# Performance work log

Measured on AMD Instinct MI355X. Metric: run time of the kernel, lower is better.

## Reference

```python
"""Hybrid bidirectional encoder trunk: parallel mLSTM and retention branches merged by sigmoid gates, then a gated conv-FFN, with DeepNorm post-LayerNorm.

Inputs:  x_prompt (BATCH, SEQ, D_MODEL), x_sample (DEC_BATCH, DEC_SEQ, D_MODEL), per-layer weights stacked on a leading DEPTH axis.
Outputs: (y_prompt (BATCH, SEQ, D_MODEL), y_sample (DEC_BATCH, DEC_SEQ, D_MODEL)).
"""
import jax, jax.numpy as jnp
from jax import lax
import numpy as np

D_MODEL = 1024
BATCH = 32
SEQ = 2048
DEPTH = 2
DEC_BATCH = 8
DEC_SEQ = 4096

A_HEADS = 4
A_V = D_MODEL // A_HEADS
A_QK = A_V // 2
B_HEADS = 4
B_V = D_MODEL // B_HEADS
B_QK = D_MODEL // B_HEADS
D_FF = ((8 * D_MODEL // 3 + 127) // 128) * 128
CONV_W = 3
CHUNK = 128
ALPHA = (2 * DEPTH) ** 0.25
BETA = (8 * DEPTH) ** -0.25
LN_EPS = 1e-5
ROPE_BASE = 10000.0

A_QK_W = A_HEADS * A_QK
A_V_W = A_HEADS * A_V
A_GATE_W = 2 * 2 * A_HEADS
B_QK_W = B_HEADS * B_QK
B_V_W = B_HEADS * B_V
SPLITS = (A_QK_W, A_QK_W, A_V_W, A_V_W, A_GATE_W, B_QK_W, B_QK_W, B_V_W, B_V_W, D_MODEL, D_MODEL)
N_IN = sum(SPLITS)


def layer_norm(x, g, b):
    xf = x.astype(jnp.float32)
    mu = jnp.mean(xf, -1, keepdims=True)
    var = jnp.mean(jnp.square(xf - mu), -1, keepdims=True)
    return ((xf - mu) * lax.rsqrt(var + LN_EPS)).astype(x.dtype) * g + b


def head_norm(h, g, out_dtype):
    hf = h.astype(jnp.float32)
    mu = jnp.mean(hf, -1, keepdims=True)
    var = jnp.mean(jnp.square(hf - mu), -1, keepdims=True)
    y = (hf - mu) * lax.rsqrt(var + LN_EPS)
    return y.reshape(h.shape[0], h.shape[1], -1).astype(out_dtype) * g


def split_cols(u):
    idx = [int(v) for v in np.cumsum(SPLITS)[:-1]]
    return jnp.split(u, idx, axis=-1)


def to_heads(a, n_heads):
    b, s, _ = a.shape
    return a.reshape(b, s, n_heads, -1).transpose(0, 2, 1, 3)


def rope(t, cos, sin):
    c = cos[:, None, :]
    s = sin[:, None, :]
    t1, t2 = jnp.split(t, 2, axis=-1)
    return jnp.concatenate([t1 * c - t2 * s, t1 * s + t2 * c], axis=-1)


def to_chunks(a):
    b, h, s = a.shape[:3]
    return jnp.moveaxis(a.reshape(b, h, s // CHUNK, CHUNK, *a.shape[3:]), 2, 0)


def from_chunks(a):
    n, b, h, l, d = a.shape
    return jnp.moveaxis(a, 0, 2).reshape(b, h, n * l, d)


def mlstm_chunkwise(q, k, v, i_pre, logf):
    """One-direction mLSTM, chunkwise-parallel with running-max stabiliser.
    q,k (B,H,S,dk); v (B,H,S,dv); i_pre (exp input gate preact), logf (log sigmoid forget) (B,H,S) float32.
    h_t = (C_t q_t) / max(|n_t . q_t|, 1), states kept scaled by exp(-m)."""
    b, h, _, dk = q.shape
    dv = v.shape[-1]
    tri = jnp.tril(jnp.ones((CHUNK, CHUNK), dtype=bool))

    def step(carry, xs):
        C, nv, m = carry
        qb, kb, vb, ib, fb = xs
        cb = jnp.cumsum(fb, axis=-1)
        dmat = jnp.where(tri, cb[..., :, None] - cb[..., None, :] + ib[..., None, :], -jnp.inf)
        inter = cb + m[..., None]
        m_t = jnp.maximum(inter, jnp.max(dmat, axis=-1))
        w_inter = jnp.exp(inter - m_t)
        p = jnp.einsum('bhtd,bhsd->bhts', qb, kb) * jnp.exp(dmat - m_t[..., None])
        num = jnp.einsum('bhts,bhsv->bhtv', p, vb) + w_inter[..., None] * jnp.einsum('bhtd,bhdv->bhtv', qb, C)
        den = jnp.sum(p, axis=-1) + w_inter * jnp.einsum('bhtd,bhd->bht', qb, nv)
        h_out = num / jnp.maximum(jnp.abs(den), jnp.exp(-m_t))[..., None]
        c_last = cb[..., -1]
        g_s = c_last[..., None] - cb + ib
        m_new = jnp.maximum(c_last + m, jnp.max(g_s, axis=-1))
        w_s = jnp.exp(g_s - m_new[..., None])
        dec = jnp.exp(c_last + m - m_new)
        kw = kb * w_s[..., None]
        C = dec[..., None, None] * C + jnp.einsum('bhsd,bhsv->bhdv', kw, vb)
        nv = dec[..., None] * nv + jnp.sum(kw, axis=2)
        return (C, nv, m_new), h_out

    init = (jnp.zeros((b, h, dk, dv), jnp.float32), jnp.zeros((b, h, dk), jnp.float32),
            jnp.zeros((b, h), jnp.float32))
    _, hs = lax.scan(step, init, (to_chunks(q), to_chunks(k), to_chunks(v), to_chunks(i_pre), to_chunks(logf)))
    return from_chunks(hs)


def retention_chunkwise(q, k, v, lg):
    """One-direction retention, chunkwise-recurrent form, per-head decay gamma = exp(lg).
    q,k (B,H,S,dk); v (B,H,S,dv); lg (H,) float32, negative."""
    b, h, _, dk = q.shape
    dv = v.shape[-1]
    pos = jnp.arange(CHUNK, dtype=jnp.float32)
    diff = pos[:, None] - pos[None, :]
    dmat = jnp.where(diff >= 0, jnp.exp(lg[:, None, None] * jnp.maximum(diff, 0.0)), 0.0)
    w_inter = jnp.exp(lg[:, None] * (pos + 1.0))
    w_state = jnp.exp(lg[:, None] * (CHUNK - 1.0 - pos))
    chunk_dec = jnp.exp(lg * CHUNK)

    def step(R, xs):
        qb, kb, vb = xs
        a = jnp.einsum('bhtd,bhsd->bhts', qb, kb) * dmat
        o = jnp.einsum('bhts,bhsv->bhtv', a, vb) + w_inter[..., None] * jnp.einsum('bhtd,bhdv->bhtv', qb, R)
        R = chunk_dec[:, None, None] * R + jnp.einsum('bhsd,bhsv->bhdv', kb * w_state[..., None], vb)
        return R, o

    init = jnp.zeros((b, h, dk, dv), jnp.float32)
    _, os_ = lax.scan(step, init, (to_chunks(q), to_chunks(k), to_chunks(v)))
    return from_chunks(os_)


def flip_s(a):
    return jnp.flip(a, axis=2)


def encoder_layer(x, cos, sin, w_in, b_if, lg, g_a, g_b, w_o, ln1_g, ln1_b,
                  w_up, conv_w, conv_b, w_down, ln2_g, ln2_b):
    bsz, s, _ = x.shape
    dt = x.dtype
    u = jnp.einsum('bsd,dn->bsn', x, w_in)
    qa, ka, va, oa, gif, qb, kb, vb, gb, m_a, m_b = split_cols(u)

    qa = to_heads(qa, A_HEADS) * (A_QK ** -0.5)
    ka = to_heads(ka, A_HEADS)
    va = to_heads(va, A_HEADS)
    gif = gif.astype(jnp.float32).reshape(bsz, s, 2, 2, A_HEADS) + b_if.astype(jnp.float32)
    i_pre = jnp.transpose(gif[:, :, :, 0, :], (2, 0, 3, 1))
    logf = jnp.transpose(jax.nn.log_sigmoid(gif[:, :, :, 1, :]), (2, 0, 3, 1))
    h_f = mlstm_chunkwise(qa, ka, va, i_pre[0], logf[0])
    h_bw = flip_s(mlstm_chunkwise(flip_s(qa), flip_s(ka), flip_s(va), flip_s(i_pre[1]), flip_s(logf[1])))
    h_a = (h_f + h_bw).transpose(0, 2, 1, 3)
    h_a = h_a * jax.nn.sigmoid(oa.astype(jnp.float32)).reshape(bsz, s, A_HEADS, A_V)
    y_a = head_norm(h_a, g_a, dt)

    qb = rope(qb.reshape(bsz, s, B_HEADS, B_QK), cos, sin).transpose(0, 2, 1, 3)
    kb = (rope(kb.reshape(bsz, s, B_HEADS, B_QK), cos, sin) * (B_QK ** -0.5)).transpose(0, 2, 1, 3)
    vb = to_heads(vb, B_HEADS)
    lg = lg.astype(jnp.float32)
    r_f = retention_chunkwise(qb, kb, vb, lg[0])
    r_bw = flip_s(retention_chunkwise(flip_s(qb), flip_s(kb), flip_s(vb), lg[1]))
    y_b = head_norm((r_f + r_bw).transpose(0, 2, 1, 3), g_b, dt) * jax.nn.silu(gb)

    merged = jax.nn.sigmoid(m_a) * y_a + jax.nn.sigmoid(m_b) * y_b
    x = layer_norm(ALPHA * x + jnp.einsum('bsd,de->bse', merged, w_o), ln1_g, ln1_b)

    hu = jnp.einsum('bsd,df->bsf', x, w_up)
    hp = jnp.pad(hu, ((0, 0), (1, 1), (0, 0)))
    hc = conv_w[0] * hp[:, :-2] + conv_w[1] * hp[:, 1:-1] + conv_w[2] * hp[:, 2:] + conv_b
    val, gate = jnp.split(hc, 2, axis=-1)
    f = jax.nn.gelu(gate) * val
    x = layer_norm(ALPHA * x + jnp.einsum('bsf,fd->bsd', f, w_down), ln2_g, ln2_b)
    return x


def trunk(x, ln_in_g, ln_in_b, w_in, b_if, ret_log_decay, mlstm_norm_g, ret_norm_g, w_o,
          ln1_g, ln1_b, w_up, conv_w, conv_b, w_down, ln2_g, ln2_b):
    s = x.shape[1]
    inv_freq = ROPE_BASE ** (-jnp.arange(0, B_QK, 2, dtype=jnp.float32) / B_QK)
    ang = jnp.arange(s, dtype=jnp.float32)[:, None] * inv_freq[None, :]
    cos = jnp.cos(ang).astype(x.dtype)
    sin = jnp.sin(ang).astype(x.dtype)
    x = layer_norm(x, ln_in_g, ln_in_b)
    for l in range(DEPTH):
        x = encoder_layer(x, cos, sin, w_in[l], b_if[l], ret_log_decay[l], mlstm_norm_g[l], ret_norm_g[l],
                          w_o[l], ln1_g[l], ln1_b[l], w_up[l], conv_w[l], conv_b[l], w_down[l],
                          ln2_g[l], ln2_b[l])
    return x


def setup_inputs(seed: int = 0) -> dict:
    key = jax.random.key(seed)
    ks = jax.random.split(key, 24)
    f32 = jnp.float32

    def nrm(k, shape, scale):
        return jax.random.normal(k, shape, f32) * scale

    x_prompt = nrm(ks[0], (BATCH, SEQ, D_MODEL), 1.0)
    x_sample = nrm(ks[1], (DEC_BATCH, DEC_SEQ, D_MODEL), 1.0)
    ln_in_g = 1.0 + nrm(ks[2], (D_MODEL,), 0.02)
    ln_in_b = nrm(ks[3], (D_MODEL,), 0.02)
    w_in = nrm(ks[4], (DEPTH, D_MODEL, N_IN), D_MODEL ** -0.5)
    i_bias = nrm(ks[5], (DEPTH, 2, A_HEADS), 0.1)
    f_bias = jnp.linspace(3.0, 6.0, A_HEADS, dtype=f32) + nrm(ks[6], (DEPTH, 2, A_HEADS), 0.1)
    b_if = jnp.stack([i_bias, f_bias], axis=2)
    base = jnp.log1p(-(2.0 ** (-5.0 - jnp.arange(B_HEADS, dtype=f32))))
    ret_log_decay = base * jnp.exp(nrm(ks[7], (DEPTH, 2, B_HEADS), 0.1))
    mlstm_norm_g = 1.0 + nrm(ks[8], (DEPTH, A_V_W), 0.02)
    ret_norm_g = 1.0 + nrm(ks[9], (DEPTH, B_V_W), 0.02)
    w_o = nrm(ks[10], (DEPTH, D_MODEL, D_MODEL), BETA * D_MODEL ** -0.5)
    ln1_g = 1.0 + nrm(ks[11], (DEPTH, D_MODEL), 0.02)
    ln1_b = nrm(ks[12], (DEPTH, D_MODEL), 0.02)
    w_up = nrm(ks[13], (DEPTH, D_MODEL, 2 * D_FF), D_MODEL ** -0.5)
    conv_w = nrm(ks[14], (DEPTH, CONV_W, 2 * D_FF), CONV_W ** -0.5)
    conv_b = nrm(ks[15], (DEPTH, 2 * D_FF), 0.02)
    w_down = nrm(ks[16], (DEPTH, D_FF, D_MODEL), BETA * D_FF ** -0.5)
    ln2_g = 1.0 + nrm(ks[17], (DEPTH, D_MODEL), 0.02)
    ln2_b = nrm(ks[18], (DEPTH, D_MODEL), 0.02)
    return {"x_prompt": x_prompt, "x_sample": x_sample, "ln_in_g": ln_in_g, "ln_in_b": ln_in_b,
            "w_in": w_in, "b_if": b_if, "ret_log_decay": ret_log_decay, "mlstm_norm_g": mlstm_norm_g,
            "ret_norm_g": ret_norm_g, "w_o": w_o, "ln1_g": ln1_g, "ln1_b": ln1_b, "w_up": w_up,
            "conv_w": conv_w, "conv_b": conv_b, "w_down": w_down, "ln2_g": ln2_g, "ln2_b": ln2_b}


def reference(x_prompt, x_sample, ln_in_g, ln_in_b, w_in, b_if, ret_log_decay, mlstm_norm_g, ret_norm_g,
              w_o, ln1_g, ln1_b, w_up, conv_w, conv_b, w_down, ln2_g, ln2_b):
    y_prompt = trunk(x_prompt, ln_in_g, ln_in_b, w_in, b_if, ret_log_decay, mlstm_norm_g, ret_norm_g, w_o,
                     ln1_g, ln1_b, w_up, conv_w, conv_b, w_down, ln2_g, ln2_b)
    y_sample = trunk(x_sample, ln_in_g, ln_in_b, w_in, b_if, ret_log_decay, mlstm_norm_g, ret_norm_g, w_o,
                     ln1_g, ln1_b, w_up, conv_w, conv_b, w_down, ln2_g, ln2_b)
    return (y_prompt, y_sample)
```

## Files before the change

kernel.hip:

```cpp
#include <hip/hip_runtime.h>
#include <hip/hip_cooperative_groups.h>
#include <cstdio>
namespace cg = cooperative_groups;

#define LAS __attribute__((address_space(3)))
#define DI __device__ __forceinline__
typedef unsigned short bf16_t;
typedef short bf16x8 __attribute__((ext_vector_type(8)));
typedef float f32x4 __attribute__((ext_vector_type(4)));
typedef float f32x16 __attribute__((ext_vector_type(16)));
typedef unsigned u32x4 __attribute__((ext_vector_type(4)));
typedef unsigned u32x2 __attribute__((ext_vector_type(2)));

constexpr int DM = 1024, NIN = 9232, DFF = 2816, NUP = 5632;
constexpr int NNORM = 7168, NTR = 2048, NW = NNORM + NTR;
constexpr int TTOT = 98304, TPROMPT = 65536;
constexpr int LDS_BYTES = 151552 + 16;
constexpr float ALPHA = 1.41421356237f;
constexpr float LN_EPS = 1e-5f;

struct KArgs {
    const float* in[18];
    float* out; char* ws; unsigned* bar;
    int G; int pad;
// ... 276 lines not shown
        const int n = (int)(i % N), kc = (int)(i / N);
        const float* w = W + (size_t)(kc * 8) * N + n;
        float v[8];
#pragma unroll
        for (int j = 0; j < 8; ++j) v[j] = w[(size_t)j * N];
        u32x4 o; o.x = pk2(v[0], v[1]); o.y = pk2(v[2], v[3]); o.z = pk2(v[4], v[5]); o.w = pk2(v[6], v[7]);
        *(u32x4*)(WT + (size_t)n * K + kc * 8) = o;
    }
}
DI void phase_prep(const Params& p, int tid) {
    const long gtid = (long)blockIdx.x * 512 + tid, gsz = (long)gridDim.x * 512;
    for (long i = gtid; i < 2L * NW * 128; i += gsz) {
        const int n = (int)(i % NW), kc = (int)((i / NW) % 128), l = (int)(i / ((long)NW * 128));
        int src; float sc = 1.f;
        if (n < NNORM) {
            if (n < 1024) src = 3088 + n;
            else if (n < 2048) { src = 4112 + (n - 1024); sc = 0.0625f; }
            else if (n < 2560) { src = n - 2048; sc = 0.08838834764831845f; }
            else if (n < 3072) src = 512 + (n - 2560);
            else if (n < 4096) src = 2048 + (n - 3072);
            else if (n < 5120) src = 6160 + (n - 4096);
            else if (n < 6144) src = 7184 + (n - 5120);
            else src = 8208 + (n - 6144);
        } else {
            const int m = n - NNORM;
            if (m < 1024) src = 1024 + m;
            else src = 5136 + (m - 1024);
        }
        const float* w = p.w_in + (size_t)l * DM * NIN + (size_t)(kc * 8) * NIN + src;
        float v[8];
#pragma unroll
        for (int j = 0; j < 8; ++j) v[j] = w[(size_t)j * NIN] * sc;
        u32x4 o; o.x = pk2(v[0], v[1]); o.y = pk2(v[2], v[3]); o.z = pk2(v[4], v[5]); o.w = pk2(v[6], v[7]);
        *(u32x4*)(p.WinT + ((size_t)l * NW + n) * DM + kc * 8) = o;
    }
    for (int l = 0; l < 2; ++l) {
        transpose_cvt(p.w_o + (size_t)l * DM * DM, p.WoT + (size_t)l * DM * DM, DM, DM, tid);
        transpose_cvt(p.w_up + (size_t)l * DM * NUP, p.WupT + (size_t)l * NUP * DM, DM, NUP, tid);
        transpose_cvt(p.w_down + (size_t)l * DFF * DM, p.WdT + (size_t)l * DM * DFF, DFF, DM, tid);
    }
    for (long i = gtid; i < 2L * 16 * 1024; i += gsz) {
        const int k = (int)(i & 1023), gi = (int)((i >> 10) & 15), l = (int)(i >> 14);
        p.WgT[i] = (bf16_t)f2bf(p.w_in[(size_t)l * DM * NIN + (size_t)k * NIN + 3072 + gi]);
    }
    for (long i = gtid; i < 4096L * 128; i += gsz) {
        const int pos = (int)(i >> 7), j = (int)(i & 127);
        const double inv = pow(10000.0, -(double)j / 128.0);
        const double ang = (double)pos * inv;
        const float c = (float)cos(ang), s = (float)sin(ang);
        p.cosT[i] = c; p.sinT[i] = s;
    }
}

DI void phase_ln(const float* src, const float* g, const float* b, float* dstf, bf16_t* dstb, int ntok, int tid,
                 unsigned char* smem, const float* wg  , const float* bias16, float* gpre) {
    const int wid = tid >> 6, lane = tid & 63;
    float* WgT = (float*)smem;
    if (wg) {
        for (int idx = tid; idx < 4096; idx += 512) {
            const int k = idx >> 2, j4 = idx & 3;
            const f32x4 w = *(const f32x4*)(wg + (size_t)k * NIN + 3072 + j4 * 4);
#pragma unroll
            for (int jj = 0; jj < 4; ++jj) WgT[(j4 * 4 + jj) * 1024 + k] = w[jj];
        }
        __syncthreads();
    }
    const int rstride = gridDim.x * 8;
    f32x4 gvv[4], bvv[4];
#pragma unroll
    for (int q = 0; q < 4; ++q) { gvv[q] = *(const f32x4*)(g + q * 256 + lane * 4); bvv[q] = *(const f32x4*)(b + q * 256 + lane * 4); }
    f32x4 nx[4];
    {
        const int r0 = blockIdx.x * 8 + wid;
        if (r0 < ntok) {
#pragma unroll
            for (int q = 0; q < 4; ++q) nx[q] = *(const f32x4*)(src + (size_t)r0 * DM + q * 256 + lane * 4);
        }
    }
    for (int row = blockIdx.x * 8 + wid; row < ntok; row += rstride) {
        f32x4 v[4]; float s = 0.f;
#pragma unroll
        for (int q = 0; q < 4; ++q) { v[q] = nx[q]; s += v[q][0] + v[q][1] + v[q][2] + v[q][3]; }
        if (row + rstride < ntok) {
#pragma unroll
            for (int q = 0; q < 4; ++q) nx[q] = *(const f32x4*)(src + (size_t)(row + rstride) * DM + q * 256 + lane * 4);
        }
#pragma unroll
        for (int o = 32; o >= 1; o >>= 1) s += __shfl_xor(s, o);
        const float mu = s * (1.f / 1024.f);
        float ss = 0.f;
#pragma unroll
        for (int q = 0; q < 4; ++q) { v[q] = v[q] - mu; ss += v[q][0] * v[q][0] + v[q][1] * v[q][1] + v[q][2] * v[q][2] + v[q][3] * v[q][3]; }
#pragma unroll
        for (int o = 32; o >= 1; o >>= 1) ss += __shfl_xor(ss, o);
        const float rstd = rsqrtf(ss * (1.f / 1024.f) + LN_EPS);
#pragma unroll
        for (int q = 0; q < 4; ++q) {
            const f32x4 y = v[q] * rstd * gvv[q] + bvv[q];
            v[q] = y;
            if (dstf) *(f32x4*)(dstf + (size_t)row * DM + q * 256 + lane * 4) = y;
            u32x2 w; w.x = pk2(y[0], y[1]); w.y = pk2(y[2], y[3]);
            if (dstb) *(u32x2*)(dstb + (size_t)row * DM + q * 256 + lane * 4) = w;
        }
        if (wg) {
            float acc[16];
#pragma unroll
            for (int gi = 0; gi < 16; ++gi) {
                float a = 0.f;
#pragma unroll
                for (int q = 0; q < 4; ++q) { const f32x4 w = *(const f32x4*)(WgT + gi * 1024 + q * 256 + lane * 4); a += v[q][0] * w[0] + v[q][1] * w[1] + v[q][2] * w[2] + v[q][3] * w[3]; }
                acc[gi] = a;
            }
#pragma unroll
            for (int st = 0; st < 4; ++st) {
                const int half = 8 >> st; const bool up = (lane >> st) & 1;
#pragma unroll
                for (int i = 0; i < 8; ++i) if (i < half) {
                    const float send = up ? acc[i] : acc[i + half];
                    const float keep = up ? acc[i + half] : acc[i];
                    acc[i] = keep + __shfl_xor(send, 1 << st);
                }
            }
            float r = acc[0];
            r += __shfl_xor(r, 16); r += __shfl_xor(r, 32);
            const int gidx = ((lane & 1) << 3) | (((lane >> 1) & 1) << 2) | (((lane >> 2) & 1) << 1) | ((lane >> 3) & 1);
            if (lane < 16) gpre[(size_t)row * 16 + gidx] = r + bias16[gidx];
        }
    }
}

DI void phase_gscan(const Params& p, const float* gpre, int nchunks, int tid) {
    const int wid = tid >> 6, lane = tid & 63;
    const int tstride = gridDim.x * 8, ntask = nchunks * 8;
    float ni0 = 0.f, nf0 = 0.f, ni1 = 0.f, nf1 = 0.f;
#define GS_LOAD(task_) do { const int ch_ = (task_) >> 3, dir_ = ((task_) >> 2) & 1, head_ = (task_) & 3; \
        const int q0_ = dir_ ? 127 - 2 * lane : 2 * lane, q1_ = dir_ ? 126 - 2 * lane : 2 * lane + 1; \
        const float* r0_ = gpre + (size_t)(ch_ * 128 + q0_) * 16 + dir_ * 8 + head_; const float* r1_ = gpre + (size_t)(ch_ * 128 + q1_) * 16 + dir_ * 8 + head_; \
        ni0 = r0_[0]; nf0 = r0_[4]; ni1 = r1_[0]; nf1 = r1_[4]; } while (0)
    { const int t0 = blockIdx.x * 8 + wid; if (t0 < ntask) GS_LOAD(t0); }
// ... 128 lines not shown
                const float yb = hb[j + k] * rb * gbv[j + k] * (gb[j + k] * sigmoidf_(gb[j + k]));
                r[k] = sigmoidf_(ma[j + k]) * ya + sigmoidf_(mb[j + k]) * yb;
            }
            ow[j >> 1] = pk2(r[0], r[1]);
        }
        u32x4* op = (u32x4*)(p.merged + (size_t)row * DM + ch0);
        op[0] = (u32x4){ow[0], ow[1], ow[2], ow[3]}; op[1] = (u32x4){ow[4], ow[5], ow[6], ow[7]};
    }
}

DI float gelu_tanh(float x) {
    const float u = 0.7978845608028654f * (x + 0.044715f * x * x * x);
    const float e = __expf(2.f * u);
    const float th = 1.f - 2.f * frcp(e + 1.f);
    return 0.5f * x * (1.f + th);
}
DI void phase_conv(const Params& p, int layer, int ntok, int S, int tid) {
    const float* cw = p.conv_w + (size_t)layer * 3 * NUP; const float* cbias = p.conv_b + (size_t)layer * NUP;
    const int wid = tid >> 6, lane = tid & 63;
    constexpr int SEG = 16, NCW = 11;
    const int ntask = NCW * (ntok / SEG);
    for (int task = blockIdx.x * 8 + wid; task < ntask; task += gridDim.x * 8) {
        const int cwv = task % NCW, seg = task / NCW;
        const int c = (cwv * 64 + lane) * 4;
        const int t0 = seg * SEG, pos0 = t0 % S;
        const f32x4 wv0 = *(const f32x4*)(cw + c), wv1 = *(const f32x4*)(cw + NUP + c), wv2 = *(const f32x4*)(cw + 2 * NUP + c), bv = *(const f32x4*)(cbias + c);
        const f32x4 wg0 = *(const f32x4*)(cw + DFF + c), wg1 = *(const f32x4*)(cw + NUP + DFF + c), wg2 = *(const f32x4*)(cw + 2 * NUP + DFF + c), bg = *(const f32x4*)(cbias + DFF + c);
        const bf16_t* hv = p.hu + (size_t)t0 * NUP + c; const bf16_t* hg = hv + DFF;
        bf16_t* op = p.ff + (size_t)t0 * DFF + c;
        const u32x2 z = {0u, 0u};
        u32x2 rv[SEG + 2], rg[SEG + 2];
        rv[0] = pos0 > 0 ? *(const u32x2*)(hv - NUP) : z; rg[0] = pos0 > 0 ? *(const u32x2*)(hg - NUP) : z;
#pragma unroll
        for (int i = 0; i < SEG; ++i) { rv[i + 1] = *(const u32x2*)(hv + (size_t)i * NUP); rg[i + 1] = *(const u32x2*)(hg + (size_t)i * NUP); }
        { const bool hn = (pos0 + SEG - 1) < S - 1; rv[SEG + 1] = hn ? *(const u32x2*)(hv + (size_t)SEG * NUP) : z; rg[SEG + 1] = hn ? *(const u32x2*)(hg + (size_t)SEG * NUP) : z; }
#pragma unroll
        for (int i = 0; i < SEG; ++i) {
            const u32x2 pv = rv[i], cv = rv[i + 1], nv = rv[i + 2], pg = rg[i], cg = rg[i + 1], ng = rg[i + 2];
            const f32x4 pvf = {bflo(pv.x), bfhi(pv.x), bflo(pv.y), bfhi(pv.y)}, cvf = {bflo(cv.x), bfhi(cv.x), bflo(cv.y), bfhi(cv.y)}, nvf = {bflo(nv.x), bfhi(nv.x), bflo(nv.y), bfhi(nv.y)};
            const f32x4 pgf = {bflo(pg.x), bfhi(pg.x), bflo(pg.y), bfhi(pg.y)}, cgf = {bflo(cg.x), bfhi(cg.x), bflo(cg.y), bfhi(cg.y)}, ngf = {bflo(ng.x), bfhi(ng.x), bflo(ng.y), bfhi(ng.y)};
            const f32x4 val = wv0 * pvf + wv1 * cvf + wv2 * nvf + bv;
            const f32x4 gat = wg0 * pgf + wg1 * cgf + wg2 * ngf + bg;
            u32x2 o; o.x = pk2(gelu_tanh(gat[0]) * val[0], gelu_tanh(gat[1]) * val[1]); o.y = pk2(gelu_tanh(gat[2]) * val[2], gelu_tanh(gat[3]) * val[3]);
            *(u32x2*)(op + (size_t)i * DFF) = o;
        }
    }
}

#define BAR_LDS() do { asm volatile("s_waitcnt lgkmcnt(0)" ::: "memory"); __builtin_amdgcn_s_barrier(); asm volatile("" ::: "memory"); } while (0)
#define BAR_ALL() do { asm volatile("s_waitcnt vmcnt(0) lgkmcnt(0)" ::: "memory"); __builtin_amdgcn_s_barrier(); asm volatile("" ::: "memory"); } while (0)
template <int DK, bool ML>
DI void mixer_item(const int tid_in, unsigned char* smem, int S, int nch, int seq, int head, int dir, int split,
                   const bf16_t* Qg, const bf16_t* Kg, const bf16_t* KTg, const bf16_t* VTg, bf16_t* Hout, const float* gates, float lgv) {
    constexpr unsigned VTW_OFF = ML ? 98304u : 114688u;
    constexpr int KS = DK / 16, NST = DK / 128, NKP = DK * 16 / 512;
    int tid = tid_in; asm volatile("" : "+v"(tid));
    const int wid = __builtin_amdgcn_readfirstlane(tid >> 6), lane = tid & 63, l31 = lane & 31, hh = lane >> 5;
    const int vt = wid >> 2, tb = vt ? 7 - wid : wid;
#define MK_BASES(lo, to) \
    const unsigned l31x = ((lo) >> 4) & 31u, hhx = (lo) >> 9; \
    const unsigned a_ks = (unsigned)(vt * 2 * KS * 1024) + (lo); \
    const unsigned a_vt = (unsigned)(65536 + vt * 8 * 1024) + (lo); \
    const unsigned a_cs = (unsigned)(81920 + vt * KS * 1024) + (lo); \
    const unsigned a_ps = (unsigned)(114688 + tb * 8 * 1024) + (lo); \
    const unsigned a_psw = (unsigned)(114688 + (tb * 8 + vt * 4) * 1024) + l31x * 16 + 8 * hhx; \
    const unsigned a_csw = (unsigned)(81920 + (vt * KS + tb * 2) * 1024) + l31x * 16 + 8 * hhx; \
    const unsigned a_cp = (to); \
    const unsigned a_tv = (unsigned)(147456 + tb * 128) + l31x * 4; \
    const unsigned a_sv = (unsigned)(147456 + vt * 256) + 16 * hhx; \
    const unsigned a_hv = 147456u + hhx * 32; \
    const unsigned a_th = 147456u + ((to) >> 2);
    LAS unsigned char* const L = (LAS unsigned char*)smem;
#define LDSB(addr, off) (L + (addr) + (off))
#define LDG(T, base, off) (*(const T*)((const char*)(base) + (unsigned)(off)))
#define KDMA(Kptr, i) __builtin_amdgcn_global_load_lds((const unsigned*)((const char*)(Kptr) + (unsigned)(tofs + (i) * 8192)), (LAS unsigned*)(L + (unsigned)wid * 1024u + (i) * 8192), 16, 0, 0)
    {
        unsigned lo0 = lane * 16, to0 = tid * 16; asm volatile("" : "+v"(lo0), "+v"(to0));
        MK_BASES(lo0, to0)
        (void)a_ks; (void)a_vt; (void)a_cs; (void)a_ps; (void)a_psw; (void)a_csw; (void)a_tv; (void)a_sv; (void)a_hv;
        for (int i = 0; i < 64 * DK * 2 / 16 / 512; ++i) *(LAS u32x4*)LDSB(a_cp, 81920 + i * 8192) = (u32x4){0u, 0u, 0u, 0u};
        if (tid < 128) *(LAS float*)LDSB(a_th, 7 * 512) = 0.f;
        if (ML) {
#pragma unroll
            for (int i = 0; i < 3; ++i) {
                const unsigned ones = (i == 0 && (lo0 & (31u * 16u)) == 0u) ? 0x3F803F80u : 0u;
                *(LAS u32x4*)LDSB(a_cp, 32768 + i * 8192) = (u32x4){ones, ones, ones, ones};
            }
        }
    }
    f32x16 stC[NST];
    f32x16 stX;
#pragma unroll
    for (int r = 0; r < 16; ++r) stX[r] = 0.f;
#pragma unroll
    for (int i = 0; i < NST; ++i)
#pragma unroll
        for (int r = 0; r < 16; ++r) stC[i][r] = 0.f;
    float m = 0.f;
    const int last = dir ? 0 : 127;
    const int c0 = dir ? nch - 1 : 0;
    const size_t blk0 = ((size_t)seq * nch + c0) * 4 + head;
    bf16x8 qf[KS];
    u32x4 vtr[2];
    u32x4 kst[NKP];
    bf16x8 qfn[KS];
    float g_b = 0.f, g_pm = 0.f, g_cb = 0.f, g_pml = 0.f, g_cbl = 0.f;
    {
        unsigned lofs = lane * 16, tofs = tid * 16; asm volatile("" : "+v"(lofs), "+v"(tofs));
        const bf16_t* Kf = Kg + blk0 * (size_t)(128 * DK);
        if (ML) {
#pragma unroll
            for (int i = 0; i < NKP; ++i) kst[i] = LDG(u32x4, Kf, tofs + i * 8192);
        } else {
#pragma unroll
            for (int i = 0; i < NKP; ++i) KDMA(Kf, i);
        }
        const bf16_t* Qf = Qg + blk0 * (size_t)(128 * DK);
#pragma unroll
        for (int ks = 0; ks < KS; ++ks) qf[ks] = LDG(bf16x8, Qf + tb * KS * 512, lofs + ks * 1024);
        const bf16_t* VTf = VTg + blk0 * (size_t)(256 * 128) + split * (2 * 8 * 512);
#pragma unroll
        for (int i = 0; i < 2; ++i) vtr[i] = LDG(u32x4, VTf, tofs + i * 8192);
        if (ML) {
            const float* gp = gates + (((size_t)seq * nch + c0) * 2 + dir) * 4 * 384 + head * 384;
            g_pml = gp[128 + last]; g_cbl = gp[256 + last];
            if (tid < 128) { g_b = gp[tid]; g_pm = gp[128 + tid]; g_cb = gp[256 + tid]; }
        }
    }
    for (int ci = 0; ci < nch; ++ci) {
        const int c = dir ? nch - 1 - ci : ci;
        const bool has_next = ci + 1 < nch;
        unsigned lofs = lane * 16, tofs = tid * 16; asm volatile("" : "+v"(lofs), "+v"(tofs));
        float lgl = lgv; asm volatile("" : "+v"(lgl));
        const float rstep = ML ? 1.f : __expf(dir ? lgl : -lgl);
        MK_BASES(lofs, tofs)
        const int cn = dir ? c - 1 : c + 1;
        const size_t blk = ((size_t)seq * nch + c) * 4 + head;
        const size_t blkn = ((size_t)seq * nch + (has_next ? cn : c)) * 4 + head;
        const bf16_t* KTf = KTg + blk * (size_t)(DK * 128);
        const bf16_t* Kfn = Kg + blkn * (size_t)(128 * DK);
        if (ML) {
#pragma unroll
            for (int i = 0; i < NKP; ++i) *(LAS u32x4*)LDSB(a_cp, i * 8192) = kst[i];
        }
#pragma unroll
        for (int i = 0; i < 2; ++i) *(LAS u32x4*)LDSB(a_cp, 65536 + i * 8192) = vtr[i];
        float dec, m_new = 0.f;
        if (ML) {
            const float Ml = fmaxf(m, g_pml);
            dec = __expf(m - Ml); m_new = g_cbl + Ml;
            if (tid < 128) {
                const float M = fmaxf(m, g_pm);
                *(LAS float*)LDSB(a_th, 0) = g_b * 1.44269504089f; *(LAS float*)LDSB(a_th, 512) = M * 1.44269504089f; *(LAS float*)LDSB(a_th, 1024) = __expf(m - M);
                *(LAS float*)LDSB(a_th, 1536) = __expf(-g_cb - M); *(LAS float*)LDSB(a_th, 2048) = __expf(g_b - Ml); *(LAS float*)LDSB(a_th, 2560) = 0.f;
            }
        } else {
            dec = __expf(lgv * 128.f);
            if (ci == 0 && tid < 128) { *(LAS float*)LDSB(a_th, 1024) = __expf(lgv * (float)(dir ? (128 - tid) : (tid + 1))); *(LAS float*)LDSB(a_th, 2048) = __expf(lgv * (float)(dir ? tid : (127 - tid))); }
        }
        auto do_d0 = [&]() {
#pragma unroll
        for (int i = 0; i < 2; ++i) {
            const unsigned pidx = (unsigned)i * 512u + (tofs >> 4);
            const unsigned s0 = ((pidx >> 6) & 7u) * 16u + ((pidx >> 5) & 1u) * 8u;
            const u32x4 vv = *(const LAS u32x4*)LDSB(a_cp, 65536 + i * 8192);
            const f32x4 w0 = *(const LAS f32x4*)(L + 147456u + 4u * 512u + s0 * 4u), w1 = *(const LAS f32x4*)(L + 147456u + 4u * 512u + s0 * 4u + 16u);
            u32x4 o;
            o.x = pk2(bflo(vv.x) * w0[0], bfhi(vv.x) * w0[1]); o.y = pk2(bflo(vv.y) * w0[2], bfhi(vv.y) * w0[3]);
            o.z = pk2(bflo(vv.z) * w1[0], bfhi(vv.z) * w1[1]); o.w = pk2(bflo(vv.w) * w1[2], bfhi(vv.w) * w1[3]);
            *(LAS u32x4*)LDSB(a_cp, VTW_OFF + i * 8192) = o;
        }
        if (ML && tid < 16) {
            const unsigned s0 = (unsigned)(tid >> 1) * 16u + (unsigned)(tid & 1) * 8u;
            const f32x4 w0 = *(const LAS f32x4*)(L + 147456u + 4u * 512u + s0 * 4u), w1 = *(const LAS f32x4*)(L + 147456u + 4u * 512u + s0 * 4u + 16u);
            u32x4 o; o.x = pk2(w0[0], w0[1]); o.y = pk2(w0[2], w0[3]); o.z = pk2(w1[0], w1[1]); o.w = pk2(w1[2], w1[3]);
            *(LAS u32x4*)(L + 40960u + ((unsigned)(tid >> 1) * 64u + 32u * (unsigned)(tid & 1)) * 16u) = o;
        }
        };
        BAR_ALL();
        if (ML) do_d0();
        {
            float rsp = 0.f;
            const int t = tb * 32 + (int)l31x;
            const float Mtt = ML ? *(const LAS float*)LDSB(a_tv, 512) : 0.f;
#pragma unroll
            for (int sbi = 0; sbi < 2; ++sbi) {
                const int sb = vt * 2 + sbi;
                if (dir ? (sb < tb) : (sb > tb)) continue;
                f32x16 acc;
#pragma unroll
                for (int r = 0; r < 16; ++r) acc[r] = 0.f;
                {
                    bf16x8 fb[2][4];
#pragma unroll
                    for (int j = 0; j < 4; ++j) fb[0][j] = *(const LAS bf16x8*)LDSB(a_ks, (sbi * KS + j) * 1024);
#pragma unroll
                    for (int g = 0; g < KS / 4; ++g) {
                        if (g + 1 < KS / 4) {
#pragma unroll
                            for (int j = 0; j < 4; ++j) fb[(g + 1) & 1][j] = *(const LAS bf16x8*)LDSB(a_ks, (sbi * KS + (g + 1) * 4 + j) * 1024);
                        }
                        __builtin_amdgcn_sched_barrier(0);
#pragma unroll
                        for (int j = 0; j < 4; ++j) acc = MFMA32(fb[g & 1][j], qf[g * 4 + j], acc);
                        __builtin_amdgcn_sched_barrier(0);
                    }
                }
                const int mb = dir ? (t - sb * 32 - 4 * (int)hhx) : (sb * 32 + 4 * (int)hhx - t);
                float wk = 0.f, wr = 0.f;
                if (!ML) { wk = __expf(-lgl * (float)mb); wr = rstep; }
#pragma unroll
                for (int q = 0; q < 4; ++q) {
                    float v[4];
                    f32x4 bs4 = {0.f, 0.f, 0.f, 0.f};
                    if (ML) bs4 = *(const LAS f32x4*)LDSB(a_sv, (sbi * 32 + 8 * q) * 4);
#pragma unroll
                    for (int jj = 0; jj < 4; ++jj) {
                        const int k = 8 * q + jj;
                        const bool ok = mb <= (dir ? k : -k);
                        const float w = ML ? __builtin_amdgcn_exp2f(bs4[jj] - Mtt) : wk;
                        v[jj] = ok ? acc[q * 4 + jj] * w : 0.f;
                        rsp += v[jj];
                        if (!ML) wk *= wr;
                    }
                    if (!ML) { wk *= wr; wk *= wr; wk *= wr; wk *= wr; }
                    u32x2 o; o.x = pk2(v[0], v[1]); o.y = pk2(v[2], v[3]);
                    *(LAS u32x2*)LDSB(a_psw, (sbi * 2 + (q >> 1)) * 1024 + (q & 1) * 512) = o;
                }
            }
            (void)rsp;
        }
        BAR_LDS();
        if (has_next) {
// ... 21 lines not shown
            for (int r = 0; r < 16; ++r) { a1[r] = 0.f; a2[r] = 0.f; }
            f32x16 a1x, a2x;
#pragma unroll
            for (int r = 0; r < 16; ++r) { a1x[r] = 0.f; a2x[r] = 0.f; }
            {
#pragma unroll
                for (int g = 0; g < 4; ++g) {
                    if (dir ? (g < tb) : (g > tb)) continue;
                    const bf16x8 fa0 = *(const LAS bf16x8*)LDSB(a_vt, (g * 2) * 1024), fa1 = *(const LAS bf16x8*)LDSB(a_vt, (g * 2 + 1) * 1024);
                    const bf16x8 fp0 = *(const LAS bf16x8*)LDSB(a_ps, (g * 2) * 1024), fp1 = *(const LAS bf16x8*)LDSB(a_ps, (g * 2 + 1) * 1024);
                    a1 = MFMA32(fa0, fp0, a1); a1 = MFMA32(fa1, fp1, a1);
                    if (ML) {
                        const bf16x8 fx0 = *(const LAS bf16x8*)(L + lofs + 32768u + (g * 2) * 1024), fx1 = *(const LAS bf16x8*)(L + lofs + 32768u + (g * 2 + 1) * 1024);
                        a1x = MFMA32(fx0, fp0, a1x); a1x = MFMA32(fx1, fp1, a1x);
                    }
                }
                bf16x8 fc[2][4];
#pragma unroll
                for (int j = 0; j < 4; ++j) fc[0][j] = *(const LAS bf16x8*)LDSB(a_cs, j * 1024);
#pragma unroll
                for (int g = 0; g < KS / 4; ++g) {
                    if (g + 1 < KS / 4) {
#pragma unroll
                        for (int j = 0; j < 4; ++j) fc[(g + 1) & 1][j] = *(const LAS bf16x8*)LDSB(a_cs, ((g + 1) * 4 + j) * 1024);
                    }
                    __builtin_amdgcn_sched_barrier(0);
#pragma unroll
                    for (int j = 0; j < 4; ++j) a2 = MFMA32(fc[g & 1][j], qf[g * 4 + j], a2);
                    __builtin_amdgcn_sched_barrier(0);
                }
            }
            if (ML) {
#pragma unroll
                for (int ks = 0; ks < KS; ++ks) { const bf16x8 fcx = *(const LAS bf16x8*)(L + lofs + 49152u + ks * 1024); a2x = MFMA32(fcx, qf[ks], a2x); }
            }
#pragma unroll
            for (int ks = 0; ks < 8; ++ks) kt[ks] = LDG(bf16x8, KTf + tb * 8 * 512, lofs + ks * 1024);
            const int t = tb * 32 + (int)l31x; const float wi = *(const LAS float*)LDSB(a_tv, 2 * 512); float inv = 1.f;
            if (ML) { const float d0v = a1x[0] + wi * a2x[0]; const float dsw = __shfl_xor(d0v, 32); const float den = hhx ? dsw : d0v; inv = frcp(fmaxf(fabsf(den), *(const LAS float*)LDSB(a_tv, 3 * 512))); }
            bf16_t* hp = Hout + ((size_t)seq * S + (size_t)c * 128 + t) * DM + head * 256 + split * 64 + vt * 32 + 4 * (int)hhx;
#pragma unroll
            for (int q = 0; q < 4; ++q) {
                u32x2 o; o.x = pk2((a1[q * 4] + wi * a2[q * 4]) * inv, (a1[q * 4 + 1] + wi * a2[q * 4 + 1]) * inv);
                o.y = pk2((a1[q * 4 + 2] + wi * a2[q * 4 + 2]) * inv, (a1[q * 4 + 3] + wi * a2[q * 4 + 3]) * inv);
                *(u32x2*)(hp + 8 * q) = o;
            }
        }
        BAR_LDS();
        if (!ML && has_next) {
            const bf16_t* VTfn = VTg + blkn * (size_t)(256 * 128) + split * (2 * 8 * 512);
#pragma unroll
            for (int i = 0; i < 2; ++i) vtr[i] = LDG(u32x4, VTfn, tofs + i * 8192);
        }
        if (!ML) { do_d0(); BAR_LDS(); }
        bf16x8 fv[8];
#pragma unroll
        for (int ks = 0; ks < 8; ++ks) fv[ks] = *(const LAS bf16x8*)LDSB(a_vt, (VTW_OFF - 65536u) + ks * 1024);
#pragma unroll
        for (int i = 0; i < NST; ++i) {
            bf16x8 ktn[8];
            if (i + 1 < NST) {
#pragma unroll
                for (int ks = 0; ks < 8; ++ks) ktn[ks] = LDG(bf16x8, KTf + (tb + 4 * (i + 1)) * 8 * 512, lofs + ks * 1024);
            }
            if (ML && vt == 0) {
#pragma unroll
                for (int r = 0; r < 16; ++r) stX[r] *= dec;
#pragma unroll
                for (int ks = 0; ks < 8; ++ks) { const bf16x8 fw = *(const LAS bf16x8*)(L + lofs + 40960u + ks * 1024); stX = MFMA32(kt[ks], fw, stX); }
#pragma unroll
                for (int q = 0; q < 4; ++q) {
                    u32x2 o; o.x = pk2(stX[q * 4], stX[q * 4 + 1]); o.y = pk2(stX[q * 4 + 2], stX[q * 4 + 3]);
                    *(LAS u32x2*)(L + 49152u + (unsigned)((tb * 2 + (q >> 1)) * 1024 + (q & 1) * 512) + l31x * 16u + 8u * hhx) = o;
                }
            }
#pragma unroll
            for (int r = 0; r < 16; ++r) stC[i][r] *= dec;
            __builtin_amdgcn_sched_barrier(0);
#pragma unroll
            for (int ks = 0; ks < 8; ++ks) stC[i] = MFMA32(kt[ks], fv[ks], stC[i]);
            __builtin_amdgcn_sched_barrier(0);
#pragma unroll
            for (int q = 0; q < 4; ++q) {
                u32x2 o; o.x = pk2(stC[i][q * 4], stC[i][q * 4 + 1]); o.y = pk2(stC[i][q * 4 + 2], stC[i][q * 4 + 3]);
                *(LAS u32x2*)LDSB(a_csw, (8 * i + (q >> 1)) * 1024 + (q & 1) * 512) = o;
            }
            if (i + 1 < NST) {
#pragma unroll
                for (int ks = 0; ks < 8; ++ks) kt[ks] = ktn[ks];
            }
            if (NST > 1 && i == 0 && has_next) {
                const bf16_t* Qfn = Qg + blkn * (size_t)(128 * DK);
#pragma unroll
                for (int ks = 0; ks < KS; ++ks) qf[ks] = LDG(bf16x8, Qfn + tb * KS * 512, lofs + ks * 1024);
            }
        }
        if (ML && has_next) {
#pragma unroll
            for (int ks = 0; ks < KS; ++ks) qf[ks] = qfn[ks];
        }
        if (ML) m = m_new;
        BAR_LDS();
    }
#undef LDSB
#undef KDMA
#undef LDG
#undef MK_BASES
}

DI void phase_mixer(const Params& p, unsigned char* smem, int layer, int S, int nseq, int tid) {
// ... 52 lines not shown
        if (old + 1u == (gen + 1u) * nloc) {
            __builtin_amdgcn_fence(__ATOMIC_RELEASE, "agent");
            asm volatile("s_waitcnt vmcnt(0)" ::: "memory");
            const unsigned og = xb_add(&bar[XB_TOP], 1u);
            const unsigned tg = og / nx;
            if (og + 1u == (tg + 1u) * nx) xb_add(&bar[XB_TOPGEN], 1u);
            else XB_SPIN(xb_ld(&bar[XB_TOPGEN]) == tg, bar);
            __builtin_amdgcn_fence(__ATOMIC_ACQUIRE, "agent");
            xb_add(&bar[XB_XGEN(b.x)], 1u);
            asm volatile("s_waitcnt vmcnt(0)" ::: "memory");
        } else {
            XB_SPIN(xb_ld(&bar[XB_XGEN(b.x)]) == gen, bar);
            __builtin_amdgcn_fence(__ATOMIC_ACQUIRE, "agent");
            asm volatile("s_waitcnt vmcnt(0)" ::: "memory");
        }
    }
    __syncthreads();
}

DI size_t al256(size_t x) { return (x + 255) & ~(size_t)255; }
DI void build_params(Params& p, const KArgs& a, char* w, int G) {
    p.x_prompt = a.in[0]; p.x_sample = a.in[1]; p.ln_in_g = a.in[2]; p.ln_in_b = a.in[3]; p.w_in = a.in[4]; p.b_if = a.in[5]; p.lg = a.in[6]; p.g_a = a.in[7]; p.g_b = a.in[8];
    p.w_o = a.in[9]; p.ln1_g = a.in[10]; p.ln1_b = a.in[11]; p.w_up = a.in[12]; p.conv_w = a.in[13]; p.conv_b = a.in[14]; p.w_down = a.in[15]; p.ln2_g = a.in[16]; p.ln2_b = a.in[17];
    p.out = a.out; p.G = G; p.pad = 0;
    size_t o = 0;
    p.WinT = (bf16_t*)(w + o); o += al256((size_t)2 * NW * DM * 2);
    p.WoT = (bf16_t*)(w + o); o += al256((size_t)2 * DM * DM * 2);
    p.WupT = (bf16_t*)(w + o); o += al256((size_t)2 * NUP * DM * 2);
    p.WdT = (bf16_t*)(w + o); o += al256((size_t)2 * DM * DFF * 2);
    p.cosT = (float*)(w + o); o += (size_t)4096 * 128 * 4; p.sinT = (float*)(w + o); o += (size_t)4096 * 128 * 4;
    p.cosTT = (float*)(w + o); o += (size_t)4096 * 128 * 4; p.sinTT = (float*)(w + o); o += (size_t)4096 * 128 * 4;
    p.gates = (float*)(w + o); o += (size_t)G * 96;
    p.gpre = (float*)(w + o); o += (size_t)G * 64;
    p.WgT = (bf16_t*)(w + o); o += 65536;
    char* ubase = w + o;
    const size_t g1 = (size_t)G * 1024;
    p.Qb = (bf16_t*)(w + o); o += 2 * g1; p.Kb = (bf16_t*)(w + o); o += 2 * g1;
    p.Qa = (bf16_t*)(w + o); o += g1; p.Ka = (bf16_t*)(w + o); o += g1;
    p.E = (bf16_t*)(w + o); o += 8 * g1;
    p.KbT = (bf16_t*)(w + o); o += 2 * g1; p.KaT = (bf16_t*)(w + o); o += g1;
    p.VaT = (bf16_t*)(w + o); o += 2 * g1; p.VbT = (bf16_t*)(w + o); o += 2 * g1;
    p.H0 = (bf16_t*)(w + o); o += 2 * g1; p.H1 = (bf16_t*)(w + o); o += 2 * g1;
    p.H2 = (bf16_t*)(w + o); o += 2 * g1; p.H3 = (bf16_t*)(w + o); o += 2 * g1;
    p.xb = p.H0; p.merged = (bf16_t*)ubase; p.hu = (bf16_t*)ubase; p.ff = (bf16_t*)(ubase + (size_t)G * NUP * 2);
}
DI void run_phase(const Params& p, unsigned char* smem, int ph, const int tid) {
    const int G = p.G;
    const int g = (ph - 1) / 19, q = (ph - 1) % 19;
    const int T0 = g * G;
    const int S = T0 < TPROMPT ? 2048 : 4096;
    const int nseq = G / S;
    float* xg = p.out + (size_t)T0 * DM;
    bf16_t* xin = (bf16_t*)xg;
    float* yb = (float*)p.H2;
    LAS unsigned char* lds = (LAS unsigned char*)smem;
    if (q == 0) return;
    const int l = (q - 1) / 9, k = (q - 1) % 9;
    pg8::StaticOrder so;
    switch (k) {
    case 0: {
        { pg8::Gemm gm{xin, p.WinT + (size_t)l * NW * DM, G, NNORM, DM}; so.init(gm.M, gm.N, (int)gridDim.x, (int)blockIdx.x); EpiInN e{&p, S, smem}; pg8::gemm_phase(lds, gm, so, e, tid); }
        { pg8::Gemm gm{p.WinT + ((size_t)l * NW + NNORM) * DM, xin, NTR, G, DM}; so.init(gm.M, gm.N, (int)gridDim.x, (int)blockIdx.x); EpiInT e{&p, S}; pg8::gemm_phase(lds, gm, so, e, tid); }
        phase_gates2(p, smem, l, xin, G / 128, tid);
    } break;
    case 1: phase_mixer(p, smem, l, S, nseq, tid); break;
    case 2: phase_merge(p, l, G, tid); break;
    case 3: { pg8::Gemm gm{p.merged, p.WoT + (size_t)l * DM * DM, G, DM, DM}; so.init(gm.M, gm.N, (int)gridDim.x, (int)blockIdx.x); EpiRes<true> e{yb, xin}; pg8::gemm_phase(lds, gm, so, e, tid); } break;
    case 4: phase_ln(yb, p.ln1_g + l * DM, p.ln1_b + l * DM, nullptr, p.xb, G, tid, smem, nullptr, nullptr, nullptr); break;
    case 5: { pg8::Gemm gm{p.xb, p.WupT + (size_t)l * NUP * DM, G, NUP, DM}; so.init(gm.M, gm.N, (int)gridDim.x, (int)blockIdx.x); EpiB16 e{p.hu, NUP}; pg8::gemm_phase(lds, gm, so, e, tid); } break;
    case 6: phase_conv(p, l, G, S, tid); break;
    case 7: { pg8::Gemm gm{p.ff, p.WdT + (size_t)l * DM * DFF, G, DM, DFF}; so.init(gm.M, gm.N, (int)gridDim.x, (int)blockIdx.x); EpiRes<true> e{yb, p.xb}; pg8::gemm_phase(lds, gm, so, e, tid); } break;
    default: {
        const int T1 = T0 + G;
        const int nrep = (l == 1 && T1 < TTOT) ? 2 : 1;
        _Pragma("nounroll") for (int rep = 0; rep < nrep; ++rep) {
            const float* src; const float* gg; const float* bb; float* df; bf16_t* db;
            if (rep == 0) { src = yb; gg = p.ln2_g + l * DM; bb = p.ln2_b + l * DM; df = l == 1 ? xg : nullptr; db = l == 1 ? nullptr : xin; }
            else { src = T1 < TPROMPT ? p.x_prompt + (size_t)T1 * DM : p.x_sample + (size_t)(T1 - TPROMPT) * DM; gg = p.ln_in_g; bb = p.ln_in_b; df = nullptr; db = (bf16_t*)(p.out + (size_t)T1 * DM); }
            phase_ln(src, gg, bb, df, db, G, tid, smem, nullptr, nullptr, nullptr);
        }
    } break;
    }
}

__global__ __launch_bounds__(512, 2) void mega(KArgs a, int ph_lo, int ph_hi) {
    extern __shared__ __attribute__((aligned(16))) unsigned char smem[];
    const int wid0 = __builtin_amdgcn_readfirstlane((int)threadIdx.x >> 6);
#define MK_TID() (wid0 * 64 + (int)__builtin_amdgcn_mbcnt_hi(~0u, __builtin_amdgcn_mbcnt_lo(~0u, 0u)))
    const bool multi = ph_hi - ph_lo > 1;
    XcdBarrier xb; xb.bar = a.bar; xb.x = 0; xb.st = (volatile LAS unsigned*)((LAS unsigned char*)smem + 151552);
    if (multi) {
        int tid1 = MK_TID(); asm volatile("" : "+v"(tid1));
        if (tid1 == 0) { xb.st[0] = 0u; xb.st[1] = 0u; }
        __syncthreads();
        xb = xcd_barrier_post(a.bar, xb.st, tid1);
    }
    if (ph_hi < -1000) cg::this_grid().sync();
    if (ph_lo == 0) {
        int tid0 = MK_TID(); asm volatile("" : "+v"(tid0));
        Params p; build_params(p, a, a.ws, a.G);
        phase_prep(p, tid0);
        phase_ln(p.x_prompt, p.ln_in_g, p.ln_in_b, nullptr, (bf16_t*)p.out, a.G, tid0, smem, nullptr, nullptr, nullptr);
        ph_lo = 1;
        if (ph_lo < ph_hi) xcd_barrier(xb, tid0);
    }
    for (int ph = ph_lo; ph < ph_hi; ++ph) {
        int wq = wid0; asm volatile("" : "+s"(wq));
        int tid = wq * 64 + (int)__builtin_amdgcn_mbcnt_hi(~0u, __builtin_amdgcn_mbcnt_lo(~0u, 0u)); asm volatile("" : "+v"(tid));
        int G = a.G; char* w = a.ws; asm volatile("" : "+s"(G));
        Params p; build_params(p, a, w, G);
        if ((ph - 1) % 19 == 0) continue;
        run_phase(p, smem, ph, tid);
        if (ph + 1 < ph_hi) xcd_barrier(xb, tid);
    }
}

#ifndef ONE_LAUNCH
#define ONE_LAUNCH 1
#endif

extern "C" void kernel_launch(void* const* d_in, const int* in_sizes, int n_in, void* d_out, int out_size, void* d_ws, size_t ws_size, hipStream_t stream) {
    static int grid = 0;
    if (grid == 0) {
        int dev = 0, cus = 0, per_cu = 0;
        hipGetDevice(&dev);
        hipDeviceGetAttribute(&cus, hipDeviceAttributeMultiprocessorCount, dev);
        hipFuncSetAttribute((const void*)mega, hipFuncAttributeMaxDynamicSharedMemorySize, LDS_BYTES);
        hipOccupancyMaxActiveBlocksPerMultiprocessor(&per_cu, (const void*)mega, 512, LDS_BYTES);
        (void)hipGetLastError();
        if (per_cu < 1) per_cu = 1;
        if (cus <= 0) cus = 256;
        grid = cus;
    }
    KArgs p{};
    for (int i = 0; i < 18; ++i) p.in[i] = (const float*)d_in[i];
    p.out = (float*)d_out; p.ws = (char*)d_ws + 16384; p.bar = (unsigned*)d_ws;
    auto need = [](size_t G) { return (size_t)2 * NW * DM * 2 + (size_t)2 * DM * DM * 2 + (size_t)2 * NUP * DM * 2 + (size_t)2 * DM * DFF * 2 + (size_t)4 * 4096 * 128 * 4 + G * 160 + G * (size_t)(NW) * 2 + G * (size_t)4 * DM * 2 + 4096 + 16384 + 65536; };
    int G = 32768;
    if (need(G) > ws_size) G = 16384;
    p.G = G;
    const int ngroups = TTOT / G;
    const int nph = 1 + ngroups * 19;
#if ONE_LAUNCH
    hipMemsetAsync(d_ws, 0, 16384, stream);
    int lo = 0, hi = nph;
    void* args[] = {&p, &lo, &hi};
    hipError_t e = hipLaunchCooperativeKernel((const void*)mega, dim3(grid), dim3(512), args, LDS_BYTES, stream);
    if (e != hipSuccess) fprintf(stderr, "cooperative launch failed: %s (grid %d)\n", hipGetErrorString(e), grid);
#else
    for (int ph = 0; ph < nph; ++ph) hipLaunchKernelGGL(mega, dim3(grid), dim3(512), LDS_BYTES, stream, p, ph, ph + 1);
#endif
}
```

Before: 12.75 ms.

## Move residual add into LayerNorm and store GEMM outputs as bf16

The Wo and down-projection GEMMs now write their outputs as bf16 through a plain store epilogue instead of an fp32 residual-add epilogue. The following LayerNorm phase reads that bf16 output plus the bf16 residual and computes y + ALPHA*x itself. This halves the bytes written and read for the intermediate buffer and removes the residual read from the GEMM epilogue. Separately, the mixer's V-weighting step (do_d0) is moved to after the global loads, which drops the ML-specific early placement and the VTW_OFF offset. The pre-norm sum now passes through bf16, which adds rounding error.

```diff
diff --git a/kernel.hip b/kernel.hip
--- a/kernel.hip
+++ b/kernel.hip
@@ -352,7 +352,8 @@
     }
 }
 
-DI void phase_ln(const float* src, const float* g, const float* b, float* dstf, bf16_t* dstb, int ntok, int tid,
+DI void phase_ln(const void* srcv, const int srcmode  , const bf16_t* xres,
+                 const float* g, const float* b, float* dstf, bf16_t* dstb, int ntok, int tid,
                  unsigned char* smem, const float* wg  , const float* bias16, float* gpre) {
     const int wid = tid >> 6, lane = tid & 63;
     float* WgT = (float*)smem;
@@ -369,22 +370,25 @@
     f32x4 gvv[4], bvv[4];
 #pragma unroll
     for (int q = 0; q < 4; ++q) { gvv[q] = *(const f32x4*)(g + q * 256 + lane * 4); bvv[q] = *(const f32x4*)(b + q * 256 + lane * 4); }
-    f32x4 nx[4];
+    u32x4 nx[4];
+#define LN_LOAD(r_) do { _Pragma("unroll") for (int q = 0; q < 4; ++q) { \
+        if (srcmode) { const u32x2 t_ = *(const u32x2*)((const bf16_t*)srcv + (size_t)(r_) * DM + q * 256 + lane * 4); \
+                       const u32x2 u_ = *(const u32x2*)(xres + (size_t)(r_) * DM + q * 256 + lane * 4); nx[q] = (u32x4){t_.x, t_.y, u_.x, u_.y}; } \
+        else nx[q] = *(const u32x4*)((const float*)srcv + (size_t)(r_) * DM + q * 256 + lane * 4); } } while (0)
     {
         const int r0 = blockIdx.x * 8 + wid;
-        if (r0 < ntok) {
-#pragma unroll
-            for (int q = 0; q < 4; ++q) nx[q] = *(const f32x4*)(src + (size_t)r0 * DM + q * 256 + lane * 4);
-        }
+        if (r0 < ntok) LN_LOAD(r0);
     }
     for (int row = blockIdx.x * 8 + wid; row < ntok; row += rstride) {
         f32x4 v[4]; float s = 0.f;
 #pragma unroll
-        for (int q = 0; q < 4; ++q) { v[q] = nx[q]; s += v[q][0] + v[q][1] + v[q][2] + v[q][3]; }
-        if (row + rstride < ntok) {
-#pragma unroll
-            for (int q = 0; q < 4; ++q) nx[q] = *(const f32x4*)(src + (size_t)(row + rstride) * DM + q * 256 + lane * 4);
-        }
+        for (int q = 0; q < 4; ++q) {
+            const u32x4 rw = nx[q];
+            v[q] = srcmode ? (f32x4){bflo(rw.x) + ALPHA * bflo(rw.z), bfhi(rw.x) + ALPHA * bfhi(rw.z), bflo(rw.y) + ALPHA * bflo(rw.w), bfhi(rw.y) + ALPHA * bfhi(rw.w)}
+                           : __builtin_bit_cast(f32x4, rw);
+            s += v[q][0] + v[q][1] + v[q][2] + v[q][3];
+        }
+        if (row + rstride < ntok) LN_LOAD(row + rstride);
 #pragma unroll
         for (int o = 32; o >= 1; o >>= 1) s += __shfl_xor(s, o);
         const float mu = s * (1.f / 1024.f);
@@ -619,7 +623,6 @@
 template <int DK, bool ML>
 DI void mixer_item(const int tid_in, unsigned char* smem, int S, int nch, int seq, int head, int dir, int split,
                    const bf16_t* Qg, const bf16_t* Kg, const bf16_t* KTg, const bf16_t* VTg, bf16_t* Hout, const float* gates, float lgv) {
-    constexpr unsigned VTW_OFF = ML ? 98304u : 114688u;
     constexpr int KS = DK / 16, NST = DK / 128, NKP = DK * 16 / 512;
     int tid = tid_in; asm volatile("" : "+v"(tid));
     const int wid = __builtin_amdgcn_readfirstlane(tid >> 6), lane = tid & 63, l31 = lane & 31, hh = lane >> 5;
@@ -725,27 +728,7 @@
             dec = __expf(lgv * 128.f);
             if (ci == 0 && tid < 128) { *(LAS float*)LDSB(a_th, 1024) = __expf(lgv * (float)(dir ? (128 - tid) : (tid + 1))); *(LAS float*)LDSB(a_th, 2048) = __expf(lgv * (float)(dir ? tid : (127 - tid))); }
         }
-        auto do_d0 = [&]() {
-#pragma unroll
-        for (int i = 0; i < 2; ++i) {
-            const unsigned pidx = (unsigned)i * 512u + (tofs >> 4);
-            const unsigned s0 = ((pidx >> 6) & 7u) * 16u + ((pidx >> 5) & 1u) * 8u;
-            const u32x4 vv = *(const LAS u32x4*)LDSB(a_cp, 65536 + i * 8192);
-            const f32x4 w0 = *(const LAS f32x4*)(L + 147456u + 4u * 512u + s0 * 4u), w1 = *(const LAS f32x4*)(L + 147456u + 4u * 512u + s0 * 4u + 16u);
-            u32x4 o;
-            o.x = pk2(bflo(vv.x) * w0[0], bfhi(vv.x) * w0[1]); o.y = pk2(bflo(vv.y) * w0[2], bfhi(vv.y) * w0[3]);
-            o.z = pk2(bflo(vv.z) * w1[0], bfhi(vv.z) * w1[1]); o.w = pk2(bflo(vv.w) * w1[2], bfhi(vv.w) * w1[3]);
-            *(LAS u32x4*)LDSB(a_cp, VTW_OFF + i * 8192) = o;
-        }
-        if (ML && tid < 16) {
-            const unsigned s0 = (unsigned)(tid >> 1) * 16u + (unsigned)(tid & 1) * 8u;
-            const f32x4 w0 = *(const LAS f32x4*)(L + 147456u + 4u * 512u + s0 * 4u), w1 = *(const LAS f32x4*)(L + 147456u + 4u * 512u + s0 * 4u + 16u);
-            u32x4 o; o.x = pk2(w0[0], w0[1]); o.y = pk2(w0[2], w0[3]); o.z = pk2(w1[0], w1[1]); o.w = pk2(w1[2], w1[3]);
-            *(LAS u32x4*)(L + 40960u + ((unsigned)(tid >> 1) * 64u + 32u * (unsigned)(tid & 1)) * 16u) = o;
-        }
-        };
         BAR_ALL();
-        if (ML) do_d0();
         {
             float rsp = 0.f;
             const int t = tb * 32 + (int)l31x;
@@ -873,10 +856,27 @@
 #pragma unroll
             for (int i = 0; i < 2; ++i) vtr[i] = LDG(u32x4, VTfn, tofs + i * 8192);
         }
-        if (!ML) { do_d0(); BAR_LDS(); }
+#pragma unroll
+        for (int i = 0; i < 2; ++i) {
+            const unsigned pidx = (unsigned)i * 512u + (tofs >> 4);
+            const unsigned s0 = ((pidx >> 6) & 7u) * 16u + ((pidx >> 5) & 1u) * 8u;
+            const u32x4 vv = *(const LAS u32x4*)LDSB(a_cp, 65536 + i * 8192);
+            const f32x4 w0 = *(const LAS f32x4*)(L + 147456u + 4u * 512u + s0 * 4u), w1 = *(const LAS f32x4*)(L + 147456u + 4u * 512u + s0 * 4u + 16u);
+            u32x4 o;
+            o.x = pk2(bflo(vv.x) * w0[0], bfhi(vv.x) * w0[1]); o.y = pk2(bflo(vv.y) * w0[2], bfhi(vv.y) * w0[3]);
+            o.z = pk2(bflo(vv.z) * w1[0], bfhi(vv.z) * w1[1]); o.w = pk2(bflo(vv.w) * w1[2], bfhi(vv.w) * w1[3]);
+            *(LAS u32x4*)LDSB(a_cp, 114688 + i * 8192) = o;
+        }
+        if (ML && tid < 16) {
+            const unsigned s0 = (unsigned)(tid >> 1) * 16u + (unsigned)(tid & 1) * 8u;
+            const f32x4 w0 = *(const LAS f32x4*)(L + 147456u + 4u * 512u + s0 * 4u), w1 = *(const LAS f32x4*)(L + 147456u + 4u * 512u + s0 * 4u + 16u);
+            u32x4 o; o.x = pk2(w0[0], w0[1]); o.y = pk2(w0[2], w0[3]); o.z = pk2(w1[0], w1[1]); o.w = pk2(w1[2], w1[3]);
+            *(LAS u32x4*)(L + 40960u + ((unsigned)(tid >> 1) * 64u + 32u * (unsigned)(tid & 1)) * 16u) = o;
+        }
+        BAR_LDS();
         bf16x8 fv[8];
 #pragma unroll
-        for (int ks = 0; ks < 8; ++ks) fv[ks] = *(const LAS bf16x8*)LDSB(a_vt, (VTW_OFF - 65536u) + ks * 1024);
+        for (int ks = 0; ks < 8; ++ks) fv[ks] = *(const LAS bf16x8*)LDSB(a_vt, (114688 - 65536) + ks * 1024);
 #pragma unroll
         for (int i = 0; i < NST; ++i) {
             bf16x8 ktn[8];
@@ -1035,7 +1035,7 @@
     const int nseq = G / S;
     float* xg = p.out + (size_t)T0 * DM;
     bf16_t* xin = (bf16_t*)xg;
-    float* yb = (float*)p.H2;
+    bf16_t* yb = p.H2;
     LAS unsigned char* lds = (LAS unsigned char*)smem;
     if (q == 0) return;
     const int l = (q - 1) / 9, k = (q - 1) % 9;
@@ -1048,19 +1048,19 @@
     } break;
     case 1: phase_mixer(p, smem, l, S, nseq, tid); break;
     case 2: phase_merge(p, l, G, tid); break;
-    case 3: { pg8::Gemm gm{p.merged, p.WoT + (size_t)l * DM * DM, G, DM, DM}; so.init(gm.M, gm.N, (int)gridDim.x, (int)blockIdx.x); EpiRes<true> e{yb, xin}; pg8::gemm_phase(lds, gm, so, e, tid); } break;
-    case 4: phase_ln(yb, p.ln1_g + l * DM, p.ln1_b + l * DM, nullptr, p.xb, G, tid, smem, nullptr, nullptr, nullptr); break;
+    case 3: { pg8::Gemm gm{p.merged, p.WoT + (size_t)l * DM * DM, G, DM, DM}; so.init(gm.M, gm.N, (int)gridDim.x, (int)blockIdx.x); EpiB16 e{yb, DM}; pg8::gemm_phase(lds, gm, so, e, tid); } break;
+    case 4: phase_ln(yb, 2, xin, p.ln1_g + l * DM, p.ln1_b + l * DM, nullptr, p.xb, G, tid, smem, nullptr, nullptr, nullptr); break;
     case 5: { pg8::Gemm gm{p.xb, p.WupT + (size_t)l * NUP * DM, G, NUP, DM}; so.init(gm.M, gm.N, (int)gridDim.x, (int)blockIdx.x); EpiB16 e{p.hu, NUP}; pg8::gemm_phase(lds, gm, so, e, tid); } break;
     case 6: phase_conv(p, l, G, S, tid); break;
-    case 7: { pg8::Gemm gm{p.ff, p.WdT + (size_t)l * DM * DFF, G, DM, DFF}; so.init(gm.M, gm.N, (int)gridDim.x, (int)blockIdx.x); EpiRes<true> e{yb, p.xb}; pg8::gemm_phase(lds, gm, so, e, tid); } break;
+    case 7: { pg8::Gemm gm{p.ff, p.WdT + (size_t)l * DM * DFF, G, DM, DFF}; so.init(gm.M, gm.N, (int)gridDim.x, (int)blockIdx.x); EpiB16 e{yb, DM}; pg8::gemm_phase(lds, gm, so, e, tid); } break;
     default: {
         const int T1 = T0 + G;
         const int nrep = (l == 1 && T1 < TTOT) ? 2 : 1;
         _Pragma("nounroll") for (int rep = 0; rep < nrep; ++rep) {
-            const float* src; const float* gg; const float* bb; float* df; bf16_t* db;
+            const void* src; const float* gg; const float* bb; float* df; bf16_t* db;
             if (rep == 0) { src = yb; gg = p.ln2_g + l * DM; bb = p.ln2_b + l * DM; df = l == 1 ? xg : nullptr; db = l == 1 ? nullptr : xin; }
             else { src = T1 < TPROMPT ? p.x_prompt + (size_t)T1 * DM : p.x_sample + (size_t)(T1 - TPROMPT) * DM; gg = p.ln_in_g; bb = p.ln_in_b; df = nullptr; db = (bf16_t*)(p.out + (size_t)T1 * DM); }
-            phase_ln(src, gg, bb, df, db, G, tid, smem, nullptr, nullptr, nullptr);
+            phase_ln(src, rep == 0 ? 2 : 0, p.xb, gg, bb, df, db, G, tid, smem, nullptr, nullptr, nullptr);
         }
     } break;
     }
@@ -1083,7 +1083,7 @@
         int tid0 = MK_TID(); asm volatile("" : "+v"(tid0));
         Params p; build_params(p, a, a.ws, a.G);
         phase_prep(p, tid0);
-        phase_ln(p.x_prompt, p.ln_in_g, p.ln_in_b, nullptr, (bf16_t*)p.out, a.G, tid0, smem, nullptr, nullptr, nullptr);
+        phase_ln(p.x_prompt, 0, nullptr, p.ln_in_g, p.ln_in_b, nullptr, (bf16_t*)p.out, a.G, tid0, smem, nullptr, nullptr, nullptr);
         ph_lo = 1;
         if (ph_lo < ph_hi) xcd_barrier(xb, tid0);
     }
```

New measurement: 12.52 ms. Within noise of the previous version (-1.8%).
